# Performance work log

Measured on AMD Instinct MI355X. Metric: run time of the kernel, lower is better.

## Reference

```python
"""One layer of a hybrid autoregressive decoder trunk (parallel gated mixers, post-norm DeepNorm).

Inputs:
  x          (BATCH, SEQ, D_MODEL) float32  residual-stream input (embedding output)
  p          (DEPTH, BATCH, SEQ, 256) float32  per-layer input embeddings
  positions  (BATCH, SEQ) int32  token positions
  plus all learned parameters (per-layer ones stacked on a leading DEPTH axis).
Output:
  (BATCH, SEQ, D_MODEL) float32

Layer i (h = LayerNorm_emb(x) before the first layer):
  z = h @ W_in  -> columns split into [attn q | attn k | attn v | indexer q | indexer k |
                   indexer head weights | gMLP u | gMLP v | gate_attn | gate_gmlp]
  A = DSA sparse attention (lightning-indexer top-k, gathered keys, T5 relative bias)
  G = chunked causal gMLP spatial gating unit (8 groups x 128 ch, 128-position chunks)
  m = sigmoid(gate_attn) * (A @ W_A) + sigmoid(gate_gmlp) * (G @ W_G)
  h = LN1(alpha * h + m @ W_out)
  r = alpha * h + PEER(h)          (product-key retrieval over 128^2 single-neuron experts)
  h = LN2(r + sigmoid(r @ W_pg) * (p[i] @ W_pp))
"""
import math
import jax, jax.numpy as jnp
from jax import lax
import numpy as np

D_MODEL = 2048
BATCH = 1
SEQ = 8192
DEPTH = 1

N_ATTN_HEADS = 8
ATTN_HEAD_DIM = 128
ATTN_WIDTH = N_ATTN_HEADS * ATTN_HEAD_DIM
N_IDX_HEADS = 16
IDX_HEAD_DIM = 64
TOPK_MAX = 256
Q_BLOCK = 128

GMLP_CHUNK = 128
GMLP_GROUPS = 8
GMLP_GROUP_DIM = 128
GMLP_WIDTH = GMLP_GROUPS * GMLP_GROUP_DIM

N_REL_BUCKETS = 32
REL_MAX_DISTANCE = 128

PEER_HEADS = 8
PEER_N_KEYS = 128
PEER_N_EXPERTS = PEER_N_KEYS * PEER_N_KEYS
PEER_QUERY_DIM = 256
PEER_HALF = PEER_QUERY_DIM // 2
PEER_TOPK = 16
PEER_TOKEN_BLOCK = 128

PLE_DIM = 256

LN_EPS = 1e-5
DEEPNORM_ALPHA = (2.0 * DEPTH) ** 0.25
DEEPNORM_BETA = (8.0 * DEPTH) ** -0.25

IN_SPLITS = (ATTN_WIDTH, ATTN_WIDTH, ATTN_WIDTH, N_IDX_HEADS * IDX_HEAD_DIM, IDX_HEAD_DIM,
             N_IDX_HEADS, GMLP_WIDTH, GMLP_WIDTH, D_MODEL, D_MODEL)
IN_WIDTH = sum(IN_SPLITS)
IN_OFFSETS = tuple(int(o) for o in np.cumsum(IN_SPLITS)[:-1])


def layer_norm(x, g, b):
    xf = x.astype(jnp.float32)
    mu = jnp.mean(xf, axis=-1, keepdims=True)
    var = jnp.mean(jnp.square(xf - mu), axis=-1, keepdims=True)
    y = (xf - mu) * lax.rsqrt(var + LN_EPS)
    return (y * g.astype(jnp.float32) + b.astype(jnp.float32)).astype(x.dtype)


def rel_bucket(dist):
    n = jnp.maximum(dist, 0)
    max_exact = N_REL_BUCKETS // 2
    nf = jnp.maximum(n, 1).astype(jnp.float32)
    large = max_exact + (jnp.log(nf / max_exact) / math.log(REL_MAX_DISTANCE / max_exact)
                         * (N_REL_BUCKETS - max_exact)).astype(jnp.int32)
    large = jnp.minimum(large, N_REL_BUCKETS - 1)
    return jnp.where(n < max_exact, n, large)


def dsa_attention(q, k, v, q_idx, k_idx, w_idx, positions, rel_bias):
    B, S = positions.shape
    top_k = min(TOPK_MAX, S // 4)
    n_blk = S // Q_BLOCK
    f32 = jnp.float32

    def to_blocks(a):
        return jnp.moveaxis(a.reshape((B, n_blk, Q_BLOCK) + a.shape[2:]), 1, 0)

    k_idx_f = k_idx.astype(f32)
    gather = jax.vmap(lambda a, i: a[i])

    def block(args):
        qb, qib, wb, pb = args
        dots = jnp.einsum('bqhd,bsd->bqhs', qib.astype(f32), k_idx_f) * (IDX_HEAD_DIM ** -0.5)
        idx_score = jnp.einsum('bqh,bqhs->bqs', wb.astype(f32) * (N_IDX_HEADS ** -0.5),
                               jax.nn.relu(dots))
        causal = positions[:, None, :] <= pb[:, :, None]
        idx_score = jnp.where(causal, idx_score, -jnp.inf)
        _, sel = lax.top_k(idx_score, top_k)
        kg = gather(k, sel)
        vg = gather(v, sel)
        kpos = gather(positions, sel)
        dist = pb[:, :, None] - kpos
        bias = jnp.moveaxis(rel_bias[rel_bucket(dist)], -1, 2)
        logits = (jnp.einsum('bqhd,bqkhd->bqhk', qb, kg).astype(f32) * (ATTN_HEAD_DIM ** -0.5)
                  + bias.astype(f32))
        logits = jnp.where((dist >= 0)[:, :, None, :], logits, -jnp.inf)
        probs = jax.nn.softmax(logits, axis=-1).astype(v.dtype)
        return jnp.einsum('bqhk,bqkhd->bqhd', probs, vg)

    out = lax.map(block, (to_blocks(q), to_blocks(q_idx), to_blocks(w_idx), to_blocks(positions)))
    return jnp.moveaxis(out, 0, 1).reshape(B, S, ATTN_WIDTH)


def chunked_sgu(u, v, w_s, b_s, ln_g, ln_b):
    B, S, _ = u.shape
    u = jax.nn.gelu(u)
    v = layer_norm(jax.nn.gelu(v), ln_g, ln_b)
    n_chunk = S // GMLP_CHUNK
    vc = v.reshape(B, n_chunk, GMLP_CHUNK, GMLP_GROUPS, GMLP_GROUP_DIM)
    mask = jnp.tril(jnp.ones((GMLP_CHUNK, GMLP_CHUNK), dtype=bool))
    w = jnp.where(mask[None], w_s, jnp.zeros_like(w_s))
    mixed = jnp.einsum('gts,bnsgc->bntgc', w, vc) + b_s.T[None, None, :, :, None]
    return u * mixed.reshape(B, S, GMLP_WIDTH)


def peer_ffn(x, w_q, sub_keys, expert_u, expert_v):
    B, S, D = x.shape
    xt = x.reshape(B * S, D)
    q = (xt @ w_q).reshape(B * S, PEER_HEADS, 2, PEER_HALF).astype(jnp.float32)
    scores = jnp.einsum('nhpd,hpkd->nhpk', q, sub_keys.astype(jnp.float32))
    half_s, half_i = lax.top_k(scores, PEER_TOPK)
    cand = half_s[:, :, 0, :, None] + half_s[:, :, 1, None, :]
    cand = cand.reshape(B * S, PEER_HEADS, PEER_TOPK * PEER_TOPK)
    best_s, best_c = lax.top_k(cand, PEER_TOPK)
    i1 = jnp.take_along_axis(half_i[:, :, 0], best_c // PEER_TOPK, axis=-1)
    i2 = jnp.take_along_axis(half_i[:, :, 1], best_c % PEER_TOPK, axis=-1)
    experts = i1 * PEER_N_KEYS + i2
    gates = jax.nn.softmax(best_s, axis=-1).astype(x.dtype)
    n_blk = (B * S) // PEER_TOKEN_BLOCK

    def block(args):
        xb, eb, gb = args
        act = jax.nn.gelu(jnp.einsum('td,thkd->thk', xb, expert_u[eb]))
        return jnp.einsum('thk,thkd->td', gb * act, expert_v[eb])

    out = lax.map(block, (xt.reshape(n_blk, PEER_TOKEN_BLOCK, D),
                          experts.reshape(n_blk, PEER_TOKEN_BLOCK, PEER_HEADS, PEER_TOPK),
                          gates.reshape(n_blk, PEER_TOKEN_BLOCK, PEER_HEADS, PEER_TOPK)))
    return out.reshape(B, S, D)


def setup_inputs(seed: int = 0) -> dict:
    key = jax.random.key(seed)
    ks = jax.random.split(key, 32)
    f32 = jnp.float32
    nrm = lambda k, shape, s: jax.random.normal(k, shape, f32) * s
    L, D = DEPTH, D_MODEL
    return {
        'x': nrm(ks[0], (BATCH, SEQ, D), 1.0),
        'p': nrm(ks[1], (DEPTH, BATCH, SEQ, PLE_DIM), 1.0),
        'positions': jnp.broadcast_to(jnp.arange(SEQ, dtype=jnp.int32), (BATCH, SEQ)),
        'ln_emb_g': 1.0 + nrm(ks[2], (D,), 0.01),
        'ln_emb_b': nrm(ks[3], (D,), 0.01),
        'rel_bias': nrm(ks[4], (N_REL_BUCKETS, N_ATTN_HEADS), 0.5),
        'w_in': nrm(ks[5], (L, D, IN_WIDTH), D ** -0.5),
        'gmlp_ln_g': 1.0 + nrm(ks[6], (L, GMLP_WIDTH), 0.01),
        'gmlp_ln_b': nrm(ks[7], (L, GMLP_WIDTH), 0.01),
        'gmlp_w_s': nrm(ks[8], (L, GMLP_GROUPS, GMLP_CHUNK, GMLP_CHUNK), 0.5 * GMLP_CHUNK ** -0.5),
        'gmlp_b_s': 1.0 + nrm(ks[9], (L, GMLP_GROUPS, GMLP_CHUNK), 0.01),
        'w_br_attn': nrm(ks[10], (L, ATTN_WIDTH, D), DEEPNORM_BETA * ATTN_WIDTH ** -0.5),
        'w_br_gmlp': nrm(ks[11], (L, GMLP_WIDTH, D), DEEPNORM_BETA * GMLP_WIDTH ** -0.5),
        'w_mix_out': nrm(ks[12], (L, D, D), DEEPNORM_BETA * D ** -0.5),
        'ln1_g': 1.0 + nrm(ks[13], (L, D), 0.01),
        'ln1_b': nrm(ks[14], (L, D), 0.01),
        'peer_w_q': nrm(ks[15], (L, D, PEER_HEADS * PEER_QUERY_DIM), D ** -0.5),
        'peer_sub_keys': nrm(ks[16], (L, PEER_HEADS, 2, PEER_N_KEYS, PEER_HALF), PEER_HALF ** -0.5),
        'peer_u': nrm(ks[17], (L, PEER_N_EXPERTS, D), D ** -0.5),
        'peer_v': nrm(ks[18], (L, PEER_N_EXPERTS, D), DEEPNORM_BETA * PEER_HEADS ** -0.5),
        'ple_w_proj': nrm(ks[19], (L, PLE_DIM, D), DEEPNORM_BETA * PLE_DIM ** -0.5),
        'ple_w_gate': nrm(ks[20], (L, D, D), D ** -0.5),
        'ln2_g': 1.0 + nrm(ks[21], (L, D), 0.01),
        'ln2_b': nrm(ks[22], (L, D), 0.01),
    }


def reference(x, p, positions, ln_emb_g, ln_emb_b, rel_bias, w_in, gmlp_ln_g, gmlp_ln_b,
              gmlp_w_s, gmlp_b_s, w_br_attn, w_br_gmlp, w_mix_out, ln1_g, ln1_b, peer_w_q,
              peer_sub_keys, peer_u, peer_v, ple_w_proj, ple_w_gate, ln2_g, ln2_b):
    B, S, _ = x.shape
    h = layer_norm(x, ln_emb_g, ln_emb_b)
    for i in range(DEPTH):
        z = h @ w_in[i]
        q, k, v, qi, ki, wi, gu, gv, ga, gg = jnp.split(z, IN_OFFSETS, axis=-1)
        attn = dsa_attention(q.reshape(B, S, N_ATTN_HEADS, ATTN_HEAD_DIM),
                             k.reshape(B, S, N_ATTN_HEADS, ATTN_HEAD_DIM),
                             v.reshape(B, S, N_ATTN_HEADS, ATTN_HEAD_DIM),
                             qi.reshape(B, S, N_IDX_HEADS, IDX_HEAD_DIM),
                             ki, wi, positions, rel_bias)
        gm = chunked_sgu(gu, gv, gmlp_w_s[i], gmlp_b_s[i], gmlp_ln_g[i], gmlp_ln_b[i])
        merged = (jax.nn.sigmoid(ga) * (attn @ w_br_attn[i])
                  + jax.nn.sigmoid(gg) * (gm @ w_br_gmlp[i]))
        h = layer_norm(DEEPNORM_ALPHA * h + merged @ w_mix_out[i], ln1_g[i], ln1_b[i])
        r = DEEPNORM_ALPHA * h + peer_ffn(h, peer_w_q[i], peer_sub_keys[i], peer_u[i], peer_v[i])
        ple = jax.nn.sigmoid(r @ ple_w_gate[i]) * (p[i] @ ple_w_proj[i])
        h = layer_norm(r + ple, ln2_g[i], ln2_b[i])
    return h
```

## Files before the change

kernel.hip:

```cpp
#include <hip/hip_runtime.h>
#include <hip/hip_cooperative_groups.h>
#include <cstdio>
#include <cstdint>
namespace cg = cooperative_groups;
#ifndef MK_COOP
#define MK_COOP 1
#endif
#define DBG_NO_ATTN 0
#define DBG_ATTN_X2 0
#define DBG_PEER_X2 0
#define DBG_NO_PEER 0
#define DBG_NO_GMLP 0
#define DBG_GMLP_X2 0
#define DBG_PLE_S 1.0f
#define DBG_MIX_S 1.0f
#define DBG_ATTN_HI_S 1.0f
#define DBG_LOGIT_S 1.0f
#define DBG_NO_BIAS 0
#define DBG_REP_PHASE -1
#define DBG_REP_SUB 0
#define DBG_ALL_CG 0
#define DBG_PEER_NEXP 128
namespace pg8 {
#define PG8_LAS __attribute__((address_space(3)))
// ... 173 lines not shown
#undef PG8_LDB
#undef PG8_MMA
#undef PG8_WAIT_V
#undef PG8_WAIT_L
#undef PG8_BAR
#undef PG8_SCHED
}
}

constexpr int SEQ = 8192, DM = 2048, INW = 10320, INW_PAD = 10496;
constexpr int AW = 1024, NIH = 16, IHD = 64, TOPK = 256, GW = 1024;
constexpr int PE_H = 8, PE_NK = 128, PE_TOPK = 16, PE_NE = 16384, PLE = 256;
constexpr float LN_EPS = 1e-5f;
constexpr float ALPHA = 1.189207115002721f;
constexpr float QSCALE = 0.08838834764831845f * 1.4426950408889634f;
constexpr int NWAVES = 8, NTHREADS = 512;
constexpr int LDS_BYTES = 147456;
constexpr int LDS_BARST = LDS_BYTES - 64;

constexpr size_t MiB = 1u << 20;
constexpr size_t WS_CTL = 0, CTL_ZERO_BYTES = 65536;
constexpr size_t WS_WA = 1 * MiB, WS_WG = 5 * MiB, WS_WMIX = 9 * MiB, WS_WQ = 17 * MiB, WS_WPG = 25 * MiB, WS_WPP = 33 * MiB, WS_SUBK = 34 * MiB;
constexpr size_t WS_PU = 35 * MiB, WS_PV = 99 * MiB, WS_STATS = 163 * MiB;
constexpr size_t WS_WIN = 164 * MiB, WS_HB = 205 * MiB;
constexpr size_t WS_Q = 237 * MiB, WS_KV = 253 * MiB, WS_QI = 285 * MiB, WS_KIWI = 301 * MiB;
constexpr size_t WS_GU = 305 * MiB, WS_GV = 321 * MiB, WS_GA = 337 * MiB, WS_GG = 369 * MiB;
constexpr size_t WS_GM = 401 * MiB, WS_ATT = 417 * MiB, WS_SC = 433 * MiB, WS_PB = 497 * MiB;
constexpr size_t WS_T = 164 * MiB, WS_MERGED = 237 * MiB, WS_H1F = 269 * MiB, WS_H1B = 333 * MiB, WS_PQ = 365 * MiB;
constexpr size_t WS_RF = 164 * MiB, WS_RB = 228 * MiB, WS_T2 = 405 * MiB;
constexpr size_t WS_PSC = 163 * MiB + 131072;
constexpr size_t WS_MASK = 501 * MiB;
constexpr size_t WS_END = 512 * MiB;

#define GAS __attribute__((address_space(1)))
#define LAS __attribute__((address_space(3)))
typedef unsigned short bf16;
typedef unsigned v4u __attribute__((ext_vector_type(4)));
typedef unsigned v2u __attribute__((ext_vector_type(2)));
typedef float f32x4 __attribute__((ext_vector_type(4)));
typedef float f32x2 __attribute__((ext_vector_type(2)));
typedef float f32x16 __attribute__((ext_vector_type(16)));
typedef short bf16x8 __attribute__((ext_vector_type(8)));
typedef __attribute__((ext_vector_type(2))) __bf16 bf2v;
#define LDS_WAIT() asm volatile("s_waitcnt lgkmcnt(0)" ::: "memory")
#define VM_WAIT() asm volatile("s_waitcnt vmcnt(0)" ::: "memory")

__device__ __forceinline__ unsigned f2bf(float f) { unsigned u = __builtin_bit_cast(unsigned, f); return (u + 0x7fffu + ((u >> 16) & 1u)) >> 16; }
typedef __bf16 bf16x2_t __attribute__((ext_vector_type(2)));
__device__ __forceinline__ unsigned pk2(float lo, float hi) { const f32x2 v = {lo, hi}; return __builtin_bit_cast(unsigned, __builtin_convertvector(v, bf16x2_t)); }
__device__ __forceinline__ float bflo(unsigned u) { return __builtin_bit_cast(float, u << 16); }
__device__ __forceinline__ float bfhi(unsigned u) { return __builtin_bit_cast(float, u & 0xffff0000u); }
__device__ __forceinline__ float bf2f(bf16 h) { return __builtin_bit_cast(float, (unsigned)h << 16); }
__device__ __forceinline__ float fast_rcp(float x) { return __builtin_amdgcn_rcpf(x); }
__device__ __forceinline__ float sigmoidf_(float x) { return fast_rcp(1.f + __expf(-x)); }
__device__ __forceinline__ float gelu_tanh(float x) { const float u = 1.5957691216057308f * (x + 0.044715f * x * x * x); return x * fast_rcp(1.f + __expf(-u)); }
__device__ __forceinline__ float wave_sum(float v) {
#pragma unroll
    for (int o = 1; o < 64; o <<= 1) v += __shfl_xor(v, o);
    return v;
}
__device__ __forceinline__ float dot2bf(unsigned a, unsigned b, float c) { return __builtin_amdgcn_fdot2_f32_bf16(__builtin_bit_cast(bf2v, a), __builtin_bit_cast(bf2v, b), c, false); }
__device__ __forceinline__ unsigned sortable(float f) { const unsigned u = __builtin_bit_cast(unsigned, f); return (u & 0x80000000u) ? ~u : (u | 0x80000000u); }

typedef const __attribute__((address_space(4))) unsigned char* kargp_t;
__device__ __forceinline__ unsigned long long karg_u64(int byte_off) {
    kargp_t ka = (kargp_t)__builtin_amdgcn_kernarg_segment_ptr();
    asm volatile("" : "+s"(ka));
    return *(const __attribute__((address_space(4))) unsigned long long*)(ka + byte_off);
}
struct Frame {
    LAS unsigned char* lds;
    int tid, lane, wave, G, bid;
    float* out; unsigned char* ws;
    __device__ __forceinline__ const float* in(int k) const { return (const float*)karg_u64(8 * k); }
};
#define MAKE_FRAME(F) Frame F; { int t_ = threadIdx.x; asm volatile("" : "+v"(t_)); F.tid = t_; F.lane = t_ & 63; F.wave = __builtin_amdgcn_readfirstlane(t_ >> 6); \
    F.G = gridDim.x; F.bid = blockIdx.x; F.lds = (LAS unsigned char*)lds_raw; F.out = (float*)karg_u64(192); F.ws = (unsigned char*)karg_u64(200); }

__device__ __forceinline__ int win_dest(int n) { return n < 4096 ? n : (n < 4176 ? n + 6144 : n - 80); }
template <bool MAP>
__device__ __forceinline__ void p0_transpose_item(const float* W, int K, int N, bf16* WT, LAS float* scr, int item, int lane) {
    const int nblk = (N + 31) / 32, kb = item / nblk, nb = item % nblk, k0 = 64 * kb, n0 = 32 * nb;
    const int nn = n0 + (lane & 31); const bool ok = nn < N;
#pragma unroll 8
    for (int i = 0; i < 32; ++i) { const int kk = 2 * i + (lane >> 5); scr[kk * 33 + (lane & 31)] = ok ? W[(size_t)(k0 + kk) * N + nn] : 0.f; }
    LDS_WAIT(); asm volatile("" ::: "memory");
    const int c = lane & 7;
#pragma unroll
    for (int j = 0; j < 4; ++j) { const int n = (lane >> 3) + 8 * j; const LAS float* s = scr + (8 * c) * 33 + n;
        v4u o; o.x = pk2(s[0 * 33], s[1 * 33]); o.y = pk2(s[2 * 33], s[3 * 33]); o.z = pk2(s[4 * 33], s[5 * 33]); o.w = pk2(s[6 * 33], s[7 * 33]);
        if (n0 + n < N) { const int drow = MAP ? win_dest(n0 + n) : (n0 + n); *(GAS v4u*)(WT + (size_t)drow * K + k0 + 8 * c) = o; } }
    LDS_WAIT(); asm volatile("" ::: "memory");
}
__device__ __forceinline__ void p0_convert(Frame& F, const float* src, bf16* dst, size_t n) {
    const size_t nth = (size_t)F.G * NTHREADS, n8 = n / 8;
    for (size_t i = (size_t)F.bid * NTHREADS + F.tid; i < n8; i += nth) {
        const f32x4 a = ((const GAS f32x4*)src)[2 * i], b = ((const GAS f32x4*)src)[2 * i + 1];
        v4u o; o.x = pk2(a.x, a.y); o.y = pk2(a.z, a.w); o.z = pk2(b.x, b.y); o.w = pk2(b.z, b.w);
        ((GAS v4u*)dst)[i] = o; }
}
__device__ __forceinline__ void ln_row(Frame& F, const float* xrow, const float* g, const float* b, bf16* ob, float* of, float* stats) {
    const GAS f32x4* xr = (const GAS f32x4*)xrow + F.lane;
    f32x4 v[8]; float s = 0.f;
#pragma unroll
    for (int j = 0; j < 8; ++j) { v[j] = xr[64 * j]; s += (v[j].x + v[j].y) + (v[j].z + v[j].w); }
    const float mean = wave_sum(s) * (1.f / DM); float s2 = 0.f;
#pragma unroll
    for (int j = 0; j < 8; ++j) { v[j] = v[j] - mean; s2 += (v[j].x * v[j].x + v[j].y * v[j].y) + (v[j].z * v[j].z + v[j].w * v[j].w); }
    const float rstd = 1.f / sqrtf(wave_sum(s2) * (1.f / DM) + LN_EPS);
    if (stats && F.lane == 0) { stats[0] = mean; stats[1] = rstd; }
#pragma unroll
    for (int j = 0; j < 8; ++j) {
        const f32x4 gg = ((const GAS f32x4*)g)[64 * j + F.lane], bb = ((const GAS f32x4*)b)[64 * j + F.lane];
        const f32x4 y = v[j] * rstd * gg + bb;
        if (ob) { v2u o; o.x = pk2(y.x, y.y); o.y = pk2(y.z, y.w); ((GAS v2u*)ob)[64 * j + F.lane] = o; }
        if (of) ((GAS f32x4*)of)[64 * j + F.lane] = y;
    }
}
__device__ __forceinline__ void p0_prologue(Frame& F) {
    LAS float* scr = (LAS float*)(F.lds + F.wave * 16384);
    const int gw = F.bid * NWAVES + F.wave, NGW = F.G * NWAVES;
    unsigned char* ws = F.ws;
    constexpr int I_IN = (DM / 64) * ((INW + 31) / 32), I_A = (AW / 64) * (DM / 32), I_G = (GW / 64) * (DM / 32), I_SQ = (DM / 64) * (DM / 32), I_PP = (PLE / 64) * (DM / 32);
    constexpr int NITEMS = I_IN + I_A + I_G + 3 * I_SQ + I_PP;
    for (int it = gw; it < NITEMS; it += NGW) {
        int r = it;
        if (r < I_IN) { p0_transpose_item<true>(F.in(6), DM, INW, (bf16*)(ws + WS_WIN), scr, r, F.lane); continue; } r -= I_IN;
        if (r < I_A) { p0_transpose_item<false>(F.in(11), AW, DM, (bf16*)(ws + WS_WA), scr, r, F.lane); continue; } r -= I_A;
        if (r < I_G) { p0_transpose_item<false>(F.in(12), GW, DM, (bf16*)(ws + WS_WG), scr, r, F.lane); continue; } r -= I_G;
        if (r < I_SQ) { p0_transpose_item<false>(F.in(13), DM, DM, (bf16*)(ws + WS_WMIX), scr, r, F.lane); continue; } r -= I_SQ;
        if (r < I_SQ) { p0_transpose_item<false>(F.in(16), DM, DM, (bf16*)(ws + WS_WQ), scr, r, F.lane); continue; } r -= I_SQ;
        if (r < I_SQ) { p0_transpose_item<false>(F.in(21), DM, DM, (bf16*)(ws + WS_WPG), scr, r, F.lane); continue; } r -= I_SQ;
        p0_transpose_item<false>(F.in(20), PLE, DM, (bf16*)(ws + WS_WPP), scr, r, F.lane);
    }
    { const size_t n16 = (size_t)(INW_PAD - INW) * DM * 2 / 16; GAS v4u* z = (GAS v4u*)(ws + WS_WIN + (size_t)INW * DM * 2);
      for (size_t i = (size_t)F.bid * NTHREADS + F.tid; i < n16; i += (size_t)F.G * NTHREADS) z[i] = (v4u){0u, 0u, 0u, 0u}; }
    for (int row = gw; row < 2 * PE_NE; row += NGW) { const int tb = row >= PE_NE ? 1 : 0, r = row - tb * PE_NE;
        const GAS f32x4* src = (const GAS f32x4*)((tb ? F.in(19) : F.in(18)) + (size_t)r * DM) + F.lane;
        f32x4 v[8]; float mx = 0.f;
#pragma unroll
        for (int j = 0; j < 8; ++j) { v[j] = src[64 * j]; mx = fmaxf(mx, fmaxf(fmaxf(fabsf(v[j].x), fabsf(v[j].y)), fmaxf(fabsf(v[j].z), fabsf(v[j].w)))); }
#pragma unroll
        for (int o = 1; o < 64; o <<= 1) mx = fmaxf(mx, __shfl_xor(mx, o));
        float sc = 1.f;
        if (mx > 1e-30f) sc = __builtin_bit_cast(float, __builtin_bit_cast(unsigned, 224.f / mx) & 0x7f800000u);
        if (F.lane == 0) ((float*)(ws + WS_PSC))[row] = 1.f / sc;
        GAS unsigned* dst = (GAS unsigned*)(ws + (tb ? WS_PV : WS_PU) + (size_t)r * DM) + F.lane;
#pragma unroll
        for (int j = 0; j < 8; ++j) { int w = __builtin_amdgcn_cvt_pk_fp8_f32(v[j].x * sc, v[j].y * sc, 0, false); w = __builtin_amdgcn_cvt_pk_fp8_f32(v[j].z * sc, v[j].w * sc, w, true); dst[64 * j] = (unsigned)w; }
    }
    p0_convert(F, F.in(17), (bf16*)(ws + WS_SUBK), (size_t)PE_H * 2 * PE_NK * 128);
    p0_convert(F, F.in(1), (bf16*)(ws + WS_PB), (size_t)SEQ * PLE);
    for (int m = gw; m < SEQ; m += NGW) ln_row(F, F.in(0) + (size_t)m * DM, F.in(3), F.in(4), (bf16*)(ws + WS_HB) + (size_t)m * DM, nullptr, (float*)(ws + WS_STATS) + 2 * m);
}

typedef GAS unsigned gu32;
#define XB_TMO      128
#define XB_XCNT(j)  (256  + 64 * (j))
#define XB_XSUB(j)  (1280 + 64 * (j))
#define XB_XGEN(j)  (2304 + 64 * (j))
#define XB_TOP      3328
#define XB_TOPGEN   3392
#define XCD_BAR_WORDS 3456
#define XB_SPIN_CAP (1u << 18)

__device__ __forceinline__ unsigned xb_ld(unsigned* p)              { return __hip_atomic_load(p, __ATOMIC_RELAXED, __HIP_MEMORY_SCOPE_AGENT); }
__device__ __forceinline__ unsigned xb_add(unsigned* p, unsigned v) { return __hip_atomic_fetch_add(p, v, __ATOMIC_RELAXED, __HIP_MEMORY_SCOPE_AGENT); }
__device__ __forceinline__ unsigned xb_xcc_id() { return (unsigned)__builtin_amdgcn_s_getreg((3 << 11) | 20) & 0xFu; }
#define XB_SPIN(cond, bar) do { unsigned _sp = 0; while (cond) { __builtin_amdgcn_s_sleep(1); \
    if ((++_sp & 255u) == 0u) { if (xb_ld(&(bar)[XB_TMO])) break; if (_sp > XB_SPIN_CAP) { atomicAdd(&(bar)[XB_TMO], 1u); break; } } } } while (0)

struct XcdBarrier {
    unsigned* bar; unsigned x;
    volatile LAS unsigned* st;
};

__device__ __forceinline__ XcdBarrier xcd_barrier_post(unsigned* bar, volatile LAS unsigned* st) {
    XcdBarrier b; b.bar = bar; b.x = xb_xcc_id(); b.st = st;
    if (threadIdx.x == 0) (void)xb_add(&bar[XB_XCNT(b.x)], 1u);
    return b;
}
__device__ __forceinline__ void xcd_barrier_complete(unsigned* bar, unsigned x, unsigned& nloc, unsigned& nx) {
    const unsigned G = gridDim.x * gridDim.y * gridDim.z;
    unsigned sum, cnt, mine, sp = 0u;
    for (;;) {
        sum = 0u; cnt = 0u; mine = 0u;
#pragma unroll
        for (unsigned j = 0; j < 16; ++j) { const unsigned c = xb_ld(&bar[XB_XCNT(j)]); sum += c; cnt += (c > 0u) ? 1u : 0u; mine = (j == x) ? c : mine; }
        if (sum == G) break;
        __builtin_amdgcn_s_sleep(1);
        if ((++sp & 255u) == 0u) { if (xb_ld(&bar[XB_TMO])) break; if (sp > XB_SPIN_CAP) { atomicAdd(&bar[XB_TMO], 1u); break; } }
    }
    nloc = mine > 0u ? mine : 1u; nx = cnt > 0u ? cnt : 1u;
}

__device__ __forceinline__ void xcd_barrier(const XcdBarrier& b) {
    asm volatile("s_waitcnt vmcnt(0)" ::: "memory");
    __syncthreads();
    if (threadIdx.x == 0) {
        unsigned* bar = b.bar;
        __builtin_amdgcn_s_waitcnt(0);
        unsigned nloc = b.st[0], nx = b.st[1];
        if (nloc == 0u) { xcd_barrier_complete(bar, b.x, nloc, nx); b.st[0] = nloc; b.st[1] = nx; }
        const unsigned old = xb_add(&bar[XB_XSUB(b.x)], 1u);
        const unsigned gen = old / nloc;
        if (old + 1u == (gen + 1u) * nloc) {
            __builtin_amdgcn_fence(__ATOMIC_RELEASE, "agent");
            asm volatile("s_waitcnt vmcnt(0)" ::: "memory");
            const unsigned og = xb_add(&bar[XB_TOP], 1u);
            const unsigned tg = og / nx;
            if (og + 1u == (tg + 1u) * nx) xb_add(&bar[XB_TOPGEN], 1u);
            else XB_SPIN(xb_ld(&bar[XB_TOPGEN]) == tg, bar);
            __builtin_amdgcn_fence(__ATOMIC_ACQUIRE, "agent");
            xb_add(&bar[XB_XGEN(b.x)], 1u);
            asm volatile("s_waitcnt vmcnt(0)" ::: "memory");
        } else {
            XB_SPIN(xb_ld(&bar[XB_XGEN(b.x)]) == gen, bar);
            __builtin_amdgcn_fence(__ATOMIC_ACQUIRE, "agent");
            asm volatile("s_waitcnt vmcnt(0)" ::: "memory");
        }
    }
    __syncthreads();
}

namespace pg8 {
struct EpiWin {
    static constexpr bool PERM = true, AFTER_DRAIN = false;
    bf16 *q, *kv, *qi, *gu, *gv, *ga, *gg, *kiwi;
    __device__ __forceinline__ void operator()(const f32x4 (&acc)[2][2][4][2], const Unit& u, int wr, int wc, int fr, int fq) const {
        const int pn = u.pn; bf16* base; int ld, colt, act = 0; float sc = 1.f;
        if (pn < 4) { base = q; ld = 1024; colt = pn * 256; sc = QSCALE; }
        else if (pn < 12) { base = kv; ld = 2048; colt = (pn - 4) * 256; }
// ... 304 lines not shown
        _Pragma("unroll") \
        for (int i = 0; i < 2; ++i) { const int c = F.tid + 512 * i; *(LAS v4u*)(Kb + (c >> 4) * ATT_KP + (c & 15) * 16) = kst[i]; *(LAS v4u*)(Vb + (c >> 4) * ATT_VP + (c & 15) * 16) = vst[i]; } \
        __syncthreads(); \
        const unsigned long long mw = mw_next; \
        if (t + 1 < ntiles) { ATT_LOAD_TILE(t + 1); mw_next = maskg[(size_t)qrow * 128 + t + 1]; } \
 \
        f32x4 S[4]; bf16x8 Kf[4][4]; \
        _Pragma("unroll") \
        for (int st = 0; st < 4; ++st) \
        _Pragma("unroll") \
            for (int ks = 0; ks < 4; ++ks) Kf[st][ks] = *(const LAS bf16x8*)(Kb + (16 * st + qi) * ATT_KP + (ks * 32 + 8 * g) * 2); \
        _Pragma("unroll") \
        for (int st = 0; st < 4; ++st) S[st] = (f32x4){0.f, 0.f, 0.f, 0.f}; \
        _Pragma("unroll") \
        for (int ks = 0; ks < 4; ++ks) \
        _Pragma("unroll") \
            for (int st = 0; st < 4; ++st) S[st] = mfma16(Kf[st][ks], Qf[ks], S[st]); \
 \
 \
        const unsigned mlo = (unsigned)(mw >> (4 * g)), mhi = (unsigned)((mw >> (4 * g)) >> 32); \
        float psum = 0.f; \
        _Pragma("unroll") \
        for (int st = 0; st < 4; ++st) \
        _Pragma("unroll") \
            for (int r = 0; r < 4; ++r) { const int bit = 16 * st + 4 * g + r; float s = S[st][r]; \
                if (NEAR_) { const int dist = qps - pos[t * 64 + bit]; if (dist >= 0 && dist < 128) s += tab[dist]; } \
                s = fminf(fmaxf(s, -120.f), 120.f); \
                const unsigned word = st < 2 ? mlo : mhi; const unsigned sel = word & (1u << ((16 * st + r) & 31)); \
                const float p = sel ? __builtin_amdgcn_exp2f(s) : 0.f; \
                S[st][r] = p; psum += p; } \
        lsum += psum; \
 \
        bf16x8 Pf[2]; \
        _Pragma("unroll") \
        for (int kk = 0; kk < 2; ++kk) { v4u w; w.x = pk2(S[2 * kk][0], S[2 * kk][1]); w.y = pk2(S[2 * kk][2], S[2 * kk][3]); w.z = pk2(S[2 * kk + 1][0], S[2 * kk + 1][1]); w.w = pk2(S[2 * kk + 1][2], S[2 * kk + 1][3]); \
            Pf[kk] = __builtin_bit_cast(bf16x8, w); } \
 \
        _Pragma("unroll") \
        for (int dt = 0; dt < 8; ++dt) \
        _Pragma("unroll") \
            for (int kk = 0; kk < 2; ++kk) { \
                LAS unsigned char* ap = Vb + (32 * kk + 4 * g + (qi >> 2)) * ATT_VP + (16 * dt + 4 * (qi & 3)) * 2; \
                const s16x4 a0 = __builtin_amdgcn_ds_read_tr16_b64_v4i16((LAS s16x4*)ap), a1 = __builtin_amdgcn_ds_read_tr16_b64_v4i16((LAS s16x4*)(ap + 16 * ATT_VP)); \
                const bf16x8 A = (bf16x8){a0[0], a0[1], a0[2], a0[3], a1[0], a1[1], a1[2], a1[3]}; \
                O[dt] = mfma16(A, Pf[kk], O[dt]); } \


__device__ __forceinline__ void attn_unit(Frame& F, int qb, int head) {
    const bf16* qg = (const bf16*)(F.ws + WS_Q); const bf16* kvb = (const bf16*)(F.ws + WS_KV);
    const unsigned long long* maskg = (const unsigned long long*)(F.ws + WS_MASK);
    const int* pos = (const int*)F.in(2);
    const int qi = F.lane & 15, g = F.lane >> 4;
    const int qrow = qb * 128 + F.wave * 16 + qi;
    LAS float* tab = (LAS float*)(F.lds + ATT_TAB);
    __syncthreads();
    if (F.tid < 128) { const float* relb = F.in(5); tab[F.tid] = (relb[(int)REL_BUCKET[F.tid] * 8 + head] - relb[31 * 8 + head]) * 1.4426950408889634f; }
    bf16x8 Qf[4];
#pragma unroll
    for (int ks = 0; ks < 4; ++ks) Qf[ks] = *(const GAS bf16x8*)(qg + (size_t)qrow * 1024 + head * 128 + ks * 32 + 8 * g);
    const int qps = pos[qrow];
    const int qpmin = pos[qb * 128 + F.wave * 16];
    f32x4 O[8];
#pragma unroll
    for (int d = 0; d < 8; ++d) O[d] = (f32x4){0.f, 0.f, 0.f, 0.f};
    float lsum = 0.f;
    const int ntiles = 2 * (qb + 1);
    int tnear = ntiles;
    while (tnear > 0 && (qpmin - pos[(tnear - 1) * 64 + 63]) < 113) --tnear;
    v4u kst[2], vst[2];
    ATT_LOAD_TILE(0);
    unsigned long long mw_next = maskg[(size_t)qrow * 128];
    int t = 0;
    for (; t < tnear; ++t) { ATT_TILE_BODY(false) }
    for (; t < ntiles; ++t) { ATT_TILE_BODY(true) }
    lsum += __shfl_xor(lsum, 16); lsum += __shfl_xor(lsum, 32);
    const float inv = 1.f / lsum;
    bf16* op = (bf16*)(F.ws + WS_ATT) + (size_t)qrow * 1024 + head * 128 + 4 * g;
#pragma unroll
    for (int dt = 0; dt < 8; ++dt) { v2u w; w.x = pk2(O[dt][0] * inv, O[dt][1] * inv); w.y = pk2(O[dt][2] * inv, O[dt][3] * inv); *(GAS v2u*)(op + 16 * dt) = w; }
}

__device__ __forceinline__ float unsortable(unsigned k) { return __builtin_bit_cast(float, (k & 0x80000000u) ? (k & 0x7fffffffu) : ~k); }
#define DOT2(a, b, c) dot2bf((a), (b), (c))

__device__ __forceinline__ void peer_unit(Frame& F, int unit) {
    const int tok0 = unit * 32;
    const bf16* pq = (const bf16*)(F.ws + WS_PQ); const bf16* subk = (const bf16*)(F.ws + WS_SUBK);
    LAS float* topS = (LAS float*)F.lds; LAS int* topI = (LAS int*)(F.lds + 32768);
    LAS int* esel = (LAS int*)(F.lds + 65536); LAS float* ew = (LAS float*)(F.lds + 81920); LAS float* eu = (LAS float*)(F.lds + 98304);
    const int r = F.lane & 31, hh = F.lane >> 5;
#ifndef NO_A
    {
        const int h = F.wave;
        for (int p = 0; p < 2; ++p) {
            const int hp = h * 2 + p;
            bf16x8 Bq[8];
#pragma unroll
            for (int ks = 0; ks < 8; ++ks) Bq[ks] = *(const GAS bf16x8*)(pq + (size_t)(tok0 + r) * 2048 + hp * 128 + ks * 16 + 8 * hh);
            unsigned key[64];
#pragma unroll
            for (int kt = 0; kt < 4; ++kt) { f32x16 acc;
#pragma unroll
                for (int e = 0; e < 16; ++e) acc[e] = 0.f;
#pragma unroll
                for (int ks = 0; ks < 8; ++ks) { const bf16x8 A = *(const GAS bf16x8*)(subk + ((size_t)hp * 128 + kt * 32 + r) * 128 + ks * 16 + 8 * hh); acc = mfma32(A, Bq[ks], acc); }
#pragma unroll
                for (int e = 0; e < 16; ++e) key[kt * 16 + e] = sortable(acc[e]);
                __builtin_amdgcn_sched_barrier(0); }
            unsigned thr = 0u;
            for (int bit = 31; bit >= 0; --bit) { const unsigned cand = thr | (1u << bit); int c = 0;
#pragma unroll
                for (int i = 0; i < 64; ++i) c += (key[i] >= cand) ? 1 : 0;
                c += __shfl_xor(c, 32);
                if (c >= PE_TOPK) thr = cand; }
            int ngt = 0, neq = 0;
#pragma unroll
            for (int i = 0; i < 64; ++i) { ngt += (key[i] > thr) ? 1 : 0; neq += (key[i] == thr) ? 1 : 0; }
            const int pgt = __shfl_xor(ngt, 32), peq = __shfl_xor(neq, 32);
            int pg = hh ? pgt : 0, pe = ngt + pgt + (hh ? peq : 0);
            LAS float* ls = topS + ((r * 8 + h) * 2 + p) * 16; LAS int* li = topI + ((r * 8 + h) * 2 + p) * 16;
            unsigned thr2 = thr; asm volatile("" : "+v"(thr2));
#pragma unroll
            for (int kt = 0; kt < 4; ++kt)
#pragma unroll
                for (int e = 0; e < 16; ++e) { const unsigned k = key[kt * 16 + e]; const int kidx = kt * 32 + (e & 3) + 8 * (e >> 2) + 4 * hh;
                    if (k > thr2) { ls[pg] = unsortable(k); li[pg] = kidx; ++pg; }
                    else if (k == thr2) { if (pe < PE_TOPK) { ls[pe] = unsortable(k); li[pe] = kidx; } ++pe; } }
        }
    }
#endif
    __syncthreads();
#ifndef NO_B
    if (F.wave < 4) {
        int lnB = F.lane; asm volatile("" : "+v"(lnB));
        const int L = F.wave * 64 + lnB, tk = L >> 3, hd = L & 7;
        const LAS float* S0 = topS + ((tk * 8 + hd) * 2 + 0) * 16; const LAS int* I0 = topI + ((tk * 8 + hd) * 2 + 0) * 16;
        float s1[16]; int i1[16];
#pragma unroll
        for (int b = 0; b < 16; ++b) { s1[b] = topS[((tk * 8 + hd) * 2 + 1) * 16 + b]; i1[b] = topI[((tk * 8 + hd) * 2 + 1) * 16 + b]; }
        const float NINF = -__builtin_inff();
        float prev = __builtin_inff(), thr = NINF, top = 0.f;
        for (int round = 0; round < 16; ++round) {
            float cur = NINF;
#pragma unroll 1
            for (int a = 0; a < 16; ++a) { const float sa = S0[a];
#pragma unroll
                for (int b = 0; b < 16; ++b) { const float v = sa + s1[b]; cur = fmaxf(cur, v < prev ? v : NINF); } }
            if (round == 0) top = cur;
            thr = cur; prev = cur;
        }
        int n = 0; float den = 0.f; const int ob = tk * 128 + hd * 16;
#pragma unroll 1
        for (int a = 0; a < 16; ++a) { const float sa = S0[a]; const int ia = I0[a] * PE_NK;
#pragma unroll
            for (int b = 0; b < 16; ++b) { const float v = sa + s1[b];
                if (v > thr && n < PE_TOPK) { const float w = __expf(v - top); esel[ob + n] = ia + i1[b]; ew[ob + n] = w; den += w; ++n; } } }
#pragma unroll 1
        for (int a = 0; a < 16; ++a) { const float sa = S0[a]; const int ia = I0[a] * PE_NK;
#pragma unroll
            for (int b = 0; b < 16; ++b) { const float v = sa + s1[b];
                if (v == thr && n < PE_TOPK) { const float w = __expf(v - top); esel[ob + n] = ia + i1[b]; ew[ob + n] = w; den += w; ++n; } } }
        const float inv = 1.f / den;
        const float* psc = (const float*)(F.ws + WS_PSC);
        for (int k = 0; k < PE_TOPK; ++k) { const int e = esel[ob + k]; ew[ob + k] *= inv * psc[PE_NE + e]; eu[ob + k] = psc[e]; }
    }
#endif
    __syncthreads();
#ifndef NO_C
    {
        int lnC = F.lane; asm volatile("" : "+v"(lnC));
        const float* h1f = (const float*)(F.ws + WS_H1F);
        const unsigned char* PU = (const unsigned char*)(F.ws + WS_PU); const unsigned char* PV = (const unsigned char*)(F.ws + WS_PV);
        float* rf = (float*)(F.ws + WS_RF); bf16* rb = (bf16*)(F.ws + WS_RB);
#pragma unroll 1
        for (int tt = 0; tt < 4; ++tt) {
            const int tl = F.wave * 4 + tt, tok = tok0 + tl;
            f32x2 xv[16], o[16];
#pragma unroll
            for (int i = 0; i < 2; ++i)
#pragma unroll
                for (int c = 0; c < 4; ++c) { const f32x4 hv = *(const GAS f32x4*)(h1f + (size_t)tok * DM + i * 1024 + lnC * 16 + c * 4);
                    xv[i * 8 + c * 2] = (f32x2){hv.x, hv.y}; xv[i * 8 + c * 2 + 1] = (f32x2){hv.z, hv.w}; }
#pragma unroll
            for (int e = 0; e < 16; ++e) o[e] = (f32x2){0.f, 0.f};
#pragma unroll 1
            for (int e0 = 0; e0 < DBG_PEER_NEXP; e0 += 4) {
                v4u uq[4][2], vq[4][2]; float gv[4], su[4];
#pragma unroll
                for (int k = 0; k < 4; ++k) { const int id = __builtin_amdgcn_readfirstlane(esel[tl * 128 + e0 + k]); gv[k] = ew[tl * 128 + e0 + k]; su[k] = eu[tl * 128 + e0 + k];
                    const GAS v4u* up = (const GAS v4u*)(PU + (size_t)id * DM) + lnC; const GAS v4u* vp = (const GAS v4u*)(PV + (size_t)id * DM) + lnC;
                    uq[k][0] = up[0]; uq[k][1] = up[64]; vq[k][0] = vp[0]; vq[k][1] = vp[64]; }
                float av[4];
#pragma unroll
                for (int k = 0; k < 4; ++k) { f32x2 acc = (f32x2){0.f, 0.f};
#pragma unroll
                    for (int i = 0; i < 2; ++i)
#pragma unroll
                        for (int c = 0; c < 4; ++c) { const int w = (int)uq[k][i][c];
                            acc = __builtin_amdgcn_cvt_pk_f32_fp8(w, false) * xv[i * 8 + c * 2] + acc; acc = __builtin_amdgcn_cvt_pk_f32_fp8(w, true) * xv[i * 8 + c * 2 + 1] + acc; }
                    av[k] = acc.x + acc.y; }
#pragma unroll
                for (int k = 0; k < 4; ++k) av[k] = wave_sum(av[k]);
#pragma unroll
                for (int k = 0; k < 4; ++k) { const float a = gv[k] * gelu_tanh(av[k] * su[k]); const f32x2 a2 = (f32x2){a, a};
#pragma unroll
                    for (int i = 0; i < 2; ++i)
#pragma unroll
                        for (int c = 0; c < 4; ++c) { const int w = (int)vq[k][i][c];
                            o[i * 8 + c * 2] = __builtin_amdgcn_cvt_pk_f32_fp8(w, false) * a2 + o[i * 8 + c * 2]; o[i * 8 + c * 2 + 1] = __builtin_amdgcn_cvt_pk_f32_fp8(w, true) * a2 + o[i * 8 + c * 2 + 1]; } }
            }
#pragma unroll
            for (int i = 0; i < 2; ++i)
#pragma unroll
                for (int c = 0; c < 4; ++c) { const size_t off = (size_t)tok * DM + i * 1024 + lnC * 16 + c * 4;
                    f32x2 ra = xv[i * 8 + c * 2] * ALPHA + o[i * 8 + c * 2], rbv = xv[i * 8 + c * 2 + 1] * ALPHA + o[i * 8 + c * 2 + 1];
#if DBG_NO_PEER
                    ra = xv[i * 8 + c * 2] * ALPHA; rbv = xv[i * 8 + c * 2 + 1] * ALPHA;
#endif
                    *(GAS f32x4*)(rf + off) = (f32x4){ra.x, ra.y, rbv.x, rbv.y};
                    v2u w; w.x = pk2(ra.x, ra.y); w.y = pk2(rbv.x, rbv.y); *(GAS v2u*)(rb + off) = w; }
        }
    }
#endif
    __syncthreads();
}

struct Args { const float* in[24]; float* out; unsigned char* ws; int ph_lo, ph_hi; };
constexpr int N_PHASES = 11;

__global__ void __launch_bounds__(NTHREADS, 2) mega_fwd(Args args) {
    extern __shared__ __attribute__((aligned(16))) unsigned char lds_raw[];
    const int lo = args.ph_lo, hi = args.ph_hi;
#if MK_COOP
    cg::grid_group grid = cg::this_grid();
    if (threadIdx.x < 2) ((LAS unsigned*)(lds_raw + LDS_BARST))[threadIdx.x] = 0u;
    __syncthreads();
    XcdBarrier xbar = xcd_barrier_post((unsigned*)(args.ws + WS_CTL) + 1024, (volatile LAS unsigned*)((LAS unsigned char*)lds_raw + LDS_BARST));
    int nbar_ = 0;
#if DBG_ALL_CG
#define GRID_BAR() grid.sync()
#else
#define GRID_BAR() do { if (nbar_++ == 0) grid.sync(); else xcd_barrier(xbar); } while (0)
#endif
#else
#define GRID_BAR() do {} while (0)
#endif
#define IN(k) (lo <= (k) && (k) < hi)
#define NREP(k) ((k) == DBG_REP_PHASE ? 2 : 1)
#define BOTH(k) (IN(k) && IN((k) + 1))

// ... 123 lines not shown
```

Baseline: 2.405 ms.

## Replace PEER product-key top-k selection with bitonic sorts and truncated radix threshold

The PEER stage-B selection used 16 rounds of a 256-candidate max scan; it is replaced by bitonic-sorting both 16-entry sub-key lists, forming only the 50 pairs with (a+1)(b+1)<=16, and bitonic-sorting those with the index packed into the low key bits. Stage A's radix threshold search stops at bit 16, so near-ties are treated as equal. The prologue weight transpose and the fp8 quantization of the PEER u/v tables now issue their loads in batches first to raise memory-level parallelism. Packing indices into the low mantissa bits and truncating the threshold lower score precision and can change which experts win near-ties.

```diff
diff --git a/kernel.hip b/kernel.hip
--- a/kernel.hip
+++ b/kernel.hip
@@ -279,8 +279,11 @@
 __device__ __forceinline__ void p0_transpose_item(const float* W, int K, int N, bf16* WT, LAS float* scr, int item, int lane) {
     const int nblk = (N + 31) / 32, kb = item / nblk, nb = item % nblk, k0 = 64 * kb, n0 = 32 * nb;
     const int nn = n0 + (lane & 31); const bool ok = nn < N;
-#pragma unroll 8
-    for (int i = 0; i < 32; ++i) { const int kk = 2 * i + (lane >> 5); scr[kk * 33 + (lane & 31)] = ok ? W[(size_t)(k0 + kk) * N + nn] : 0.f; }
+    float tv[32];
+#pragma unroll
+    for (int i = 0; i < 32; ++i) { const int kk = 2 * i + (lane >> 5); tv[i] = ok ? W[(size_t)(k0 + kk) * N + nn] : 0.f; }
+#pragma unroll
+    for (int i = 0; i < 32; ++i) { const int kk = 2 * i + (lane >> 5); scr[kk * 33 + (lane & 31)] = tv[i]; }
     LDS_WAIT(); asm volatile("" ::: "memory");
     const int c = lane & 7;
 #pragma unroll
@@ -332,19 +335,28 @@
     }
     { const size_t n16 = (size_t)(INW_PAD - INW) * DM * 2 / 16; GAS v4u* z = (GAS v4u*)(ws + WS_WIN + (size_t)INW * DM * 2);
       for (size_t i = (size_t)F.bid * NTHREADS + F.tid; i < n16; i += (size_t)F.G * NTHREADS) z[i] = (v4u){0u, 0u, 0u, 0u}; }
-    for (int row = gw; row < 2 * PE_NE; row += NGW) { const int tb = row >= PE_NE ? 1 : 0, r = row - tb * PE_NE;
-        const GAS f32x4* src = (const GAS f32x4*)((tb ? F.in(19) : F.in(18)) + (size_t)r * DM) + F.lane;
-        f32x4 v[8]; float mx = 0.f;
-#pragma unroll
-        for (int j = 0; j < 8; ++j) { v[j] = src[64 * j]; mx = fmaxf(mx, fmaxf(fmaxf(fabsf(v[j].x), fabsf(v[j].y)), fmaxf(fabsf(v[j].z), fabsf(v[j].w)))); }
-#pragma unroll
-        for (int o = 1; o < 64; o <<= 1) mx = fmaxf(mx, __shfl_xor(mx, o));
-        float sc = 1.f;
-        if (mx > 1e-30f) sc = __builtin_bit_cast(float, __builtin_bit_cast(unsigned, 224.f / mx) & 0x7f800000u);
-        if (F.lane == 0) ((float*)(ws + WS_PSC))[row] = 1.f / sc;
-        GAS unsigned* dst = (GAS unsigned*)(ws + (tb ? WS_PV : WS_PU) + (size_t)r * DM) + F.lane;
-#pragma unroll
-        for (int j = 0; j < 8; ++j) { int w = __builtin_amdgcn_cvt_pk_fp8_f32(v[j].x * sc, v[j].y * sc, 0, false); w = __builtin_amdgcn_cvt_pk_fp8_f32(v[j].z * sc, v[j].w * sc, w, true); dst[64 * j] = (unsigned)w; }
+    for (int row0 = gw; row0 < 2 * PE_NE; row0 += 2 * NGW) {
+        f32x4 v[2][8]; float mx[2];
+#pragma unroll
+        for (int h = 0; h < 2; ++h) { const int row = row0 + h * NGW, tb = row >= PE_NE ? 1 : 0, r = row - tb * PE_NE;
+            const GAS f32x4* src = (const GAS f32x4*)((tb ? F.in(19) : F.in(18)) + (size_t)r * DM) + F.lane;
+#pragma unroll
+            for (int j = 0; j < 8; ++j) v[h][j] = src[64 * j]; }
+#pragma unroll
+        for (int h = 0; h < 2; ++h) { float m_ = 0.f;
+#pragma unroll
+            for (int j = 0; j < 8; ++j) m_ = fmaxf(m_, fmaxf(fmaxf(fabsf(v[h][j].x), fabsf(v[h][j].y)), fmaxf(fabsf(v[h][j].z), fabsf(v[h][j].w))));
+#pragma unroll
+            for (int o = 1; o < 64; o <<= 1) m_ = fmaxf(m_, __shfl_xor(m_, o));
+            mx[h] = m_; }
+#pragma unroll
+        for (int h = 0; h < 2; ++h) { const int row = row0 + h * NGW, tb = row >= PE_NE ? 1 : 0, r = row - tb * PE_NE;
+            float sc = 1.f;
+            if (mx[h] > 1e-30f) sc = __builtin_bit_cast(float, __builtin_bit_cast(unsigned, 224.f / mx[h]) & 0x7f800000u);
+            if (F.lane == 0) ((float*)(ws + WS_PSC))[row] = 1.f / sc;
+            GAS unsigned* dst = (GAS unsigned*)(ws + (tb ? WS_PV : WS_PU) + (size_t)r * DM) + F.lane;
+#pragma unroll
+            for (int j = 0; j < 8; ++j) { int w = __builtin_amdgcn_cvt_pk_fp8_f32(v[h][j].x * sc, v[h][j].y * sc, 0, false); w = __builtin_amdgcn_cvt_pk_fp8_f32(v[h][j].z * sc, v[h][j].w * sc, w, true); dst[64 * j] = (unsigned)w; } }
     }
     p0_convert(F, F.in(17), (bf16*)(ws + WS_SUBK), (size_t)PE_H * 2 * PE_NK * 128);
     p0_convert(F, F.in(1), (bf16*)(ws + WS_PB), (size_t)SEQ * PLE);
@@ -815,6 +827,15 @@
 
 __device__ __forceinline__ float unsortable(unsigned k) { return __builtin_bit_cast(float, (k & 0x80000000u) ? (k & 0x7fffffffu) : ~k); }
 #define DOT2(a, b, c) dot2bf((a), (b), (c))
+template <int N> __device__ __forceinline__ void bitonic_desc(unsigned (&k)[N]) {
+#pragma unroll
+    for (int size = 2; size <= N; size <<= 1)
+#pragma unroll
+        for (int stride = size >> 1; stride > 0; stride >>= 1)
+#pragma unroll
+            for (int i = 0; i < N; ++i) { const int l = i ^ stride;
+                if (l > i) { const bool desc = (i & size) == 0; const unsigned hi = k[i] > k[l] ? k[i] : k[l], lo = k[i] > k[l] ? k[l] : k[i]; k[i] = desc ? hi : lo; k[l] = desc ? lo : hi; } }
+}
 
 __device__ __forceinline__ void peer_unit(Frame& F, int unit) {
     const int tok0 = unit * 32;
@@ -822,6 +843,7 @@
     LAS float* topS = (LAS float*)F.lds; LAS int* topI = (LAS int*)(F.lds + 32768);
     LAS int* esel = (LAS int*)(F.lds + 65536); LAS float* ew = (LAS float*)(F.lds + 81920); LAS float* eu = (LAS float*)(F.lds + 98304);
     const int r = F.lane & 31, hh = F.lane >> 5;
+    for (int repAB = 0; repAB < (DBG_REP_SUB == 3 ? 2 : 1); ++repAB) {
 #ifndef NO_A
     {
         const int h = F.wave;
@@ -841,24 +863,25 @@
                 for (int e = 0; e < 16; ++e) key[kt * 16 + e] = sortable(acc[e]);
                 __builtin_amdgcn_sched_barrier(0); }
             unsigned thr = 0u;
-            for (int bit = 31; bit >= 0; --bit) { const unsigned cand = thr | (1u << bit); int c = 0;
+            for (int bit = 31; bit >= 16; --bit) { const unsigned cand = thr | (1u << bit); int c = 0;
 #pragma unroll
                 for (int i = 0; i < 64; ++i) c += (key[i] >= cand) ? 1 : 0;
                 c += __shfl_xor(c, 32);
                 if (c >= PE_TOPK) thr = cand; }
             int ngt = 0, neq = 0;
-#pragma unroll
-            for (int i = 0; i < 64; ++i) { ngt += (key[i] > thr) ? 1 : 0; neq += (key[i] == thr) ? 1 : 0; }
+            const unsigned thr_hi = thr + 0x10000u;
+#pragma unroll
+            for (int i = 0; i < 64; ++i) { ngt += (key[i] >= thr_hi) ? 1 : 0; neq += (key[i] >= thr && key[i] < thr_hi) ? 1 : 0; }
             const int pgt = __shfl_xor(ngt, 32), peq = __shfl_xor(neq, 32);
             int pg = hh ? pgt : 0, pe = ngt + pgt + (hh ? peq : 0);
             LAS float* ls = topS + ((r * 8 + h) * 2 + p) * 16; LAS int* li = topI + ((r * 8 + h) * 2 + p) * 16;
-            unsigned thr2 = thr; asm volatile("" : "+v"(thr2));
+            unsigned thr2 = thr; asm volatile("" : "+v"(thr2)); const unsigned thr2_hi = thr2 + 0x10000u;
 #pragma unroll
             for (int kt = 0; kt < 4; ++kt)
 #pragma unroll
                 for (int e = 0; e < 16; ++e) { const unsigned k = key[kt * 16 + e]; const int kidx = kt * 32 + (e & 3) + 8 * (e >> 2) + 4 * hh;
-                    if (k > thr2) { ls[pg] = unsortable(k); li[pg] = kidx; ++pg; }
-                    else if (k == thr2) { if (pe < PE_TOPK) { ls[pe] = unsortable(k); li[pe] = kidx; } ++pe; } }
+                    if (k >= thr2_hi) { ls[pg] = unsortable(k); li[pg] = kidx; ++pg; }
+                    else if (k >= thr2) { if (pe < PE_TOPK) { ls[pe] = unsortable(k); li[pe] = kidx; } ++pe; } }
         }
     }
 #endif
@@ -867,38 +890,35 @@
     if (F.wave < 4) {
         int lnB = F.lane; asm volatile("" : "+v"(lnB));
         const int L = F.wave * 64 + lnB, tk = L >> 3, hd = L & 7;
-        const LAS float* S0 = topS + ((tk * 8 + hd) * 2 + 0) * 16; const LAS int* I0 = topI + ((tk * 8 + hd) * 2 + 0) * 16;
-        float s1[16]; int i1[16];
-#pragma unroll
-        for (int b = 0; b < 16; ++b) { s1[b] = topS[((tk * 8 + hd) * 2 + 1) * 16 + b]; i1[b] = topI[((tk * 8 + hd) * 2 + 1) * 16 + b]; }
-        const float NINF = -__builtin_inff();
-        float prev = __builtin_inff(), thr = NINF, top = 0.f;
-        for (int round = 0; round < 16; ++round) {
-            float cur = NINF;
-#pragma unroll 1
-            for (int a = 0; a < 16; ++a) { const float sa = S0[a];
-#pragma unroll
-                for (int b = 0; b < 16; ++b) { const float v = sa + s1[b]; cur = fmaxf(cur, v < prev ? v : NINF); } }
-            if (round == 0) top = cur;
-            thr = cur; prev = cur;
-        }
-        int n = 0; float den = 0.f; const int ob = tk * 128 + hd * 16;
-#pragma unroll 1
-        for (int a = 0; a < 16; ++a) { const float sa = S0[a]; const int ia = I0[a] * PE_NK;
-#pragma unroll
-            for (int b = 0; b < 16; ++b) { const float v = sa + s1[b];
-                if (v > thr && n < PE_TOPK) { const float w = __expf(v - top); esel[ob + n] = ia + i1[b]; ew[ob + n] = w; den += w; ++n; } } }
-#pragma unroll 1
-        for (int a = 0; a < 16; ++a) { const float sa = S0[a]; const int ia = I0[a] * PE_NK;
-#pragma unroll
-            for (int b = 0; b < 16; ++b) { const float v = sa + s1[b];
-                if (v == thr && n < PE_TOPK) { const float w = __expf(v - top); esel[ob + n] = ia + i1[b]; ew[ob + n] = w; den += w; ++n; } } }
+        unsigned k0[16], k1[16];
+#pragma unroll
+        for (int a = 0; a < 16; ++a) { k0[a] = (sortable(topS[((tk * 8 + hd) * 2 + 0) * 16 + a]) & 0xFFFFFF80u) | (unsigned)topI[((tk * 8 + hd) * 2 + 0) * 16 + a];
+                                       k1[a] = (sortable(topS[((tk * 8 + hd) * 2 + 1) * 16 + a]) & 0xFFFFFF80u) | (unsigned)topI[((tk * 8 + hd) * 2 + 1) * 16 + a]; }
+        bitonic_desc<16>(k0); bitonic_desc<16>(k1);
+        float s0[16], s1[16];
+#pragma unroll
+        for (int a = 0; a < 16; ++a) { s0[a] = unsortable(k0[a] & 0xFFFFFF80u); s1[a] = unsortable(k1[a] & 0xFFFFFF80u); }
+        unsigned cs[64];
+        { int q = 0;
+#pragma unroll
+          for (int a = 0; a < 16; ++a)
+#pragma unroll
+              for (int b = 0; b < 16; ++b) if ((a + 1) * (b + 1) <= 16) { cs[q] = (sortable(s0[a] + s1[b]) & 0xFFFFC000u) | ((k0[a] & 127u) << 7) | (k1[b] & 127u); ++q; }
+#pragma unroll
+          for (int z = 50; z < 64; ++z) cs[z] = 0u; }
+        bitonic_desc<64>(cs);
+        const float top = unsortable(cs[0] & 0xFFFFC000u);
+        float den = 0.f, wv[16]; const int ob = tk * 128 + hd * 16;
+#pragma unroll
+        for (int n = 0; n < 16; ++n) { wv[n] = __expf(unsortable(cs[n] & 0xFFFFC000u) - top); den += wv[n]; esel[ob + n] = (int)(cs[n] & 0x3FFFu); }
         const float inv = 1.f / den;
         const float* psc = (const float*)(F.ws + WS_PSC);
-        for (int k = 0; k < PE_TOPK; ++k) { const int e = esel[ob + k]; ew[ob + k] *= inv * psc[PE_NE + e]; eu[ob + k] = psc[e]; }
+#pragma unroll
+        for (int n = 0; n < 16; ++n) { const int e = (int)(cs[n] & 0x3FFFu); ew[ob + n] = wv[n] * inv * psc[PE_NE + e]; eu[ob + n] = psc[e]; }
     }
 #endif
     __syncthreads();
+    }
 #ifndef NO_C
     {
         int lnC = F.lane; asm volatile("" : "+v"(lnC));
```

After: 2.220 ms. 7.7% less time.
